# Kernel tuning notes

Measured on AMD Instinct MI355X. Metric: run time of the kernel, lower is better.

The kernel has to match this reference:

```python
"""Hybrid decoder block with parallel head groups (Hymba-style integration).

One layer, with every token mixer applied causally:
  adaLN(c) -> RMSNorm + shift/scale -> ONE combined input projection whose columns are
  partitioned between two head groups:
    group A (512 wide): HGRN2 gated linear recurrence with state expansion (4 heads,
             key/state dim 128, value dim 128), computed chunkwise, then per-head
             RMSNorm with a swish output gate
    group B (512 wide): Conformer convolution module (GLU -> causal depthwise conv
             of width 31 -> per-position group LayerNorm over 8 channel groups -> swish)
  -> concatenation over head groups -> ONE output projection -> adaLN gate -> residual add
  -> RMSNorm + shift/scale -> ConvGLU FFN (up-projection -> causal depthwise conv of
     width 3 on the gate branch -> GELU -> product with value branch -> down-projection)
  -> adaLN gate -> residual add
  -> final RMSNorm.
Inputs: x (BATCH, SEQ, D_MODEL), c (BATCH, D_MODEL), and the parameters below.
Output: (BATCH, SEQ, D_MODEL).
"""
import jax, jax.numpy as jnp
from jax import lax

D_MODEL = 1024
BATCH = 16
SEQ = 2048
DEPTH = 1

D_MIX = D_MODEL
HG_WIDTH = D_MIX // 2
CV_WIDTH = D_MIX - HG_WIDTH
HG_HEAD_K = 128
HG_HEADS = HG_WIDTH // HG_HEAD_K
HG_HEAD_V = HG_WIDTH // HG_HEADS
CHUNK = 64
CV_KERNEL = 31
CV_GROUPS = 8
FFN_KERNEL = 3
D_FF = 2752
N_MOD = 6
EPS = 1e-6
IN_COLS = 4 * HG_WIDTH + 2 * CV_WIDTH


def rms_norm(x, g):
    x32 = x.astype(jnp.float32)
    y = x32 * lax.rsqrt(jnp.mean(x32 * x32, axis=-1, keepdims=True) + EPS)
    return (y * g.astype(jnp.float32)).astype(x.dtype)


def causal_dwconv(u, w, b):
    kw = w.shape[0]
    y = lax.conv_general_dilated(
        u, w[:, None, :].astype(u.dtype), window_strides=(1,),
        padding=[(kw - 1, 0)], dimension_numbers=("NWC", "WIO", "NWC"),
        feature_group_count=u.shape[-1])
    return y + b.astype(u.dtype)


def hgrn2_recurrence(q, f_logit, i, lb):
    """q, f_logit: (B,T,H,K); i: (B,T,H,V); lb: (H,K) lower bound in (0,1).
    f_t = lb + (1-lb) sigmoid(f_logit_t); S_t = diag(f_t) S_{t-1} + (1-f_t) outer i_t;
    o_t = S_t^T q_t. Chunkwise: exact intra-chunk part plus carried inter-chunk state."""
    B, T, H, K = q.shape
    V = i.shape[-1]
    n = T // CHUNK
    q32 = q.astype(jnp.float32)
    lb32 = lb.astype(jnp.float32)
    f = lb32 + (1.0 - lb32) * jax.nn.sigmoid(f_logit.astype(jnp.float32))
    logf = jnp.log(f)
    k32 = 1.0 - f
    v32 = i.astype(jnp.float32)

    def to_chunks(a):
        return a.reshape(B, n, CHUNK, H, a.shape[-1]).transpose(1, 0, 3, 2, 4)

    mask = jnp.tril(jnp.ones((CHUNK, CHUNK), dtype=bool))[:, :, None]

    def step(S, inp):
        qc, kc, vc, gc = inp
        b = jnp.cumsum(gc, axis=2)
        o_inter = jnp.einsum('bhtk,bhkv->bhtv', qc * jnp.exp(b), S)
        diff = b[:, :, :, None, :] - b[:, :, None, :, :]
        decay = jnp.exp(jnp.where(mask, diff, -jnp.inf))
        A = jnp.einsum('bhtk,bhsk,bhtsk->bhts', qc, kc, decay)
        o = o_inter + jnp.einsum('bhts,bhsv->bhtv', A, vc)
        b_last = b[:, :, -1:, :]
        S_new = (jnp.exp(b_last[:, :, 0, :])[..., None] * S
                 + jnp.einsum('bhsk,bhsv->bhkv', kc * jnp.exp(b_last - b), vc))
        return S_new, o

    S0 = jnp.zeros((B, H, K, V), jnp.float32)
    _, o = lax.scan(step, S0, (to_chunks(q32), to_chunks(k32), to_chunks(v32), to_chunks(logf)))
    return o.transpose(1, 0, 3, 2, 4).reshape(B, T, H, V)


def setup_inputs(seed: int = 0) -> dict:
    key = jax.random.key(seed)
    ks = jax.random.split(key, 20)
    f32 = jnp.float32
    nrm = lambda k, s, sc: jax.random.normal(k, s, f32) * sc
    return {
        "x": nrm(ks[0], (BATCH, SEQ, D_MODEL), 1.0),
        "c": nrm(ks[1], (BATCH, D_MODEL), 1.0),
        "lb_table": 1.0 + nrm(ks[2], (DEPTH + 1, HG_WIDTH), 0.1),
        "w_ada": nrm(ks[3], (DEPTH, D_MODEL, N_MOD * D_MODEL), D_MODEL ** -0.5),
        "b_ada": nrm(ks[4], (DEPTH, N_MOD * D_MODEL), 0.01),
        "norm1_g": 1.0 + nrm(ks[5], (DEPTH, D_MODEL), 0.02),
        "w_in": nrm(ks[6], (DEPTH, D_MODEL, IN_COLS), D_MODEL ** -0.5),
        "hgrn_norm_g": 1.0 + nrm(ks[7], (DEPTH, HG_HEAD_V), 0.02),
        "conv_w": nrm(ks[8], (DEPTH, CV_KERNEL, CV_WIDTH), CV_KERNEL ** -0.5),
        "conv_b": nrm(ks[9], (DEPTH, CV_WIDTH), 0.01),
        "conv_norm_g": 1.0 + nrm(ks[10], (DEPTH, CV_WIDTH), 0.02),
        "conv_norm_b": nrm(ks[11], (DEPTH, CV_WIDTH), 0.01),
        "w_out": nrm(ks[12], (DEPTH, D_MIX, D_MODEL), D_MIX ** -0.5),
        "norm2_g": 1.0 + nrm(ks[13], (DEPTH, D_MODEL), 0.02),
        "w_gu": nrm(ks[14], (DEPTH, D_MODEL, 2 * D_FF), D_MODEL ** -0.5),
        "ffn_conv_w": nrm(ks[15], (DEPTH, FFN_KERNEL, D_FF), FFN_KERNEL ** -0.5),
        "ffn_conv_b": nrm(ks[16], (DEPTH, D_FF), 0.01),
        "w_down": nrm(ks[17], (DEPTH, D_FF, D_MODEL), D_FF ** -0.5),
        "final_norm_g": 1.0 + nrm(ks[18], (D_MODEL,), 0.02),
    }


def reference(x, c, lb_table, w_ada, b_ada, norm1_g, w_in, hgrn_norm_g, conv_w, conv_b,
              conv_norm_g, conv_norm_b, w_out, norm2_g, w_gu, ffn_conv_w, ffn_conv_b,
              w_down, final_norm_g):
    B, T, _ = x.shape
    dt = x.dtype
    lb_all = jnp.cumsum(jax.nn.softmax(lb_table.astype(jnp.float32), axis=0), axis=0)
    c_act = jax.nn.silu(c)
    h = x
    for l in range(DEPTH):
        mod = (c_act @ w_ada[l] + b_ada[l]).astype(dt)
        sh1, sc1, g1, sh2, sc2, g2 = [m[:, None, :] for m in jnp.split(mod, N_MOD, axis=-1)]

        u = rms_norm(h, norm1_g[l]) * (1 + sc1) + sh1
        z = u @ w_in[l]
        zq, zf, zi, zg, za, zb = jnp.split(z, 6, axis=-1)
        hs = lambda a: a.reshape(B, T, HG_HEADS, HG_HEAD_K)
        lb = lb_all[l].reshape(HG_HEADS, HG_HEAD_K)
        o = hgrn2_recurrence(hs(zq), hs(zf), zi.reshape(B, T, HG_HEADS, HG_HEAD_V), lb)
        o = o * lax.rsqrt(jnp.mean(o * o, axis=-1, keepdims=True) + EPS)
        o = o * hgrn_norm_g[l].astype(jnp.float32)
        o = o.reshape(B, T, HG_WIDTH).astype(dt) * jax.nn.silu(zg)
        v = za * jax.nn.sigmoid(zb)
        v = causal_dwconv(v, conv_w[l], conv_b[l])
        v32 = v.astype(jnp.float32).reshape(B, T, CV_GROUPS, CV_WIDTH // CV_GROUPS)
        mu = jnp.mean(v32, axis=-1, keepdims=True)
        var = jnp.mean(jnp.square(v32 - mu), axis=-1, keepdims=True)
        v32 = ((v32 - mu) * lax.rsqrt(var + EPS)).reshape(B, T, CV_WIDTH)
        v = (v32 * conv_norm_g[l] + conv_norm_b[l]).astype(dt)
        v = jax.nn.silu(v)
        mix = jnp.concatenate([o, v], axis=-1) @ w_out[l]
        h = h + g1 * mix

        u = rms_norm(h, norm2_g[l]) * (1 + sc2) + sh2
        gate, val = jnp.split(u @ w_gu[l], 2, axis=-1)
        gate = causal_dwconv(gate, ffn_conv_w[l], ffn_conv_b[l])
        y = (jax.nn.gelu(gate, approximate=False) * val) @ w_down[l]
        h = h + g2 * y
    return rms_norm(h, final_norm_g)
```

## Files before the change

kernel.hip:

```cpp
#include <hip/hip_runtime.h>
#include <hip/hip_cooperative_groups.h>
#include <cstdio>
#include <cstdint>
namespace cg = cooperative_groups;
namespace pg8 {
#define PG8_LAS __attribute__((address_space(3)))
typedef unsigned short bf16_t;
typedef short bf16x8 __attribute__((ext_vector_type(8)));
typedef float f32x4 __attribute__((ext_vector_type(4)));
typedef unsigned u32x4 __attribute__((ext_vector_type(4)));
constexpr int BM = 256, BK = 64, HALF = 128, HTB = HALF * BK * 2  , STAGE_BYTES = 8 * HTB, NXCD = 8, WGM = 8;

__host__ __device__ __forceinline__ int lds_byte(int r, int c) { const int st = (r >> 4) * 2 + (c >> 5), rr = r & 15, cc = c & 31, ob = rr * 64 + cc * 2; return st * 1024 + (ob ^ (((ob >> 9) & 1) << 5)); }
__host__ __device__ __forceinline__ void stage_rc(int b, int& R, int& C) { const int st = b / 1024, sb = b % 1024, swz = sb ^ (((sb >> 9) & 1) << 5); R = (st >> 1) * 16 + swz / 64; C = (st & 1) * 32 + (swz % 64) / 2; }
__host__ __device__ __forceinline__ int perm32(int rho) { const int n = rho >> 4, i = rho & 15; return 8 * (i >> 2) + 4 * n + (i & 3); }

struct Unit { int pm, pn; };
struct Gemm { const bf16_t* A; const bf16_t* Bt; int M, N, K; };

struct StaticOrder {
    int nM, nN, nwg, G, c;
    __host__ __device__ void init(int M, int N, int G_, int c_) { nM = M / BM; nN = N / BM; nwg = nM * nN; G = G_; c = c_; }
    __host__ __device__ bool next(int i, Unit& u) const {
        const long L = (long)i * G + c; if (L >= nwg) return false;
// ... 15 lines not shown
    f32x2 e; e.x = __builtin_amdgcn_exp2f(s.x); e.y = __builtin_amdgcn_exp2f(s.y);
    const f32x2 m = v * (q * e), r = v - m;
    f32x2 o; o.x = v.x < 0.f ? m.x : r.x; o.y = v.y < 0.f ? m.y : r.y; return o;
}
__device__ __forceinline__ float sigm(float x) { return 1.0f / (1.0f + __expf(-x)); }
__device__ __forceinline__ u32x4 pack8(const f32x4 v0, const f32x4 v1) { u32x4 w; w.x = cvt_pk_bf16(v0[0], v0[1]); w.y = cvt_pk_bf16(v0[2], v0[3]); w.z = cvt_pk_bf16(v1[0], v1[1]); w.w = cvt_pk_bf16(v1[2], v1[3]); return w; }

struct EpiPlain {
    static constexpr bool PERM = true, AFTER_DRAIN = false;
    bf16_t* O; int ldc;
    __device__ __forceinline__ void operator()(const f32x4 (&acc)[2][2][4][2], const Unit& u, int wr, int wc, int fr, int fq) const {
        const int row0 = u.pm * BM + wr * 64 + fr, col0 = u.pn * BM + wc * 32 + 8 * fq;
#pragma unroll
        for (int ai = 0; ai < 2; ++ai)
#pragma unroll
            for (int m = 0; m < 4; ++m) { bf16_t* rowp = O + (size_t)(row0 + ai * HALF + m * 16) * ldc + col0;
#pragma unroll
                for (int bj = 0; bj < 2; ++bj) *(u32x4*)(rowp + bj * HALF) = pack8(acc[ai][bj][m][0], acc[ai][bj][m][1]); }
    }
};

struct EpiIn {
    static constexpr bool PERM = true, AFTER_DRAIN = false;
    unsigned char* base0; const float* lbt;
    __device__ __forceinline__ void operator()(const f32x4 (&acc)[2][2][4][2], const Unit& u, int wr, int wc, int fr, int fq) const {
        const int row0 = u.pm * BM + wr * 64 + fr; const int sec = u.pn >> 1;
        if (sec == 0 || sec == 2 || sec == 3) {
            bf16_t* base = (bf16_t*)(base0 + (size_t)(sec == 0 ? 0 : sec - 1) * (32u << 20));
            const int col0 = (u.pn & 1) * BM + wc * 32 + 8 * fq;
#pragma unroll
            for (int ai = 0; ai < 2; ++ai)
#pragma unroll
                for (int m = 0; m < 4; ++m) { bf16_t* rowp = base + (size_t)(row0 + ai * HALF + m * 16) * 512 + col0;
#pragma unroll
                    for (int bj = 0; bj < 2; ++bj) { f32x4 v0 = acc[ai][bj][m][0], v1 = acc[ai][bj][m][1];
                        if (sec == 3) {
#pragma unroll
                            for (int e = 0; e < 4; ++e) { v0[e] = v0[e] * sigm(v0[e]); v1[e] = v1[e] * sigm(v1[e]); } }
                        *(u32x4*)(rowp + bj * HALF) = pack8(v0, v1); } }
        } else if (sec == 1) {
            const int col0 = (u.pn & 1) * BM + wc * 32 + 8 * fq;
            f32x4 lb[2][2];
#pragma unroll
            for (int bj = 0; bj < 2; ++bj)
#pragma unroll
                for (int n = 0; n < 2; ++n) { const f32x4 t0 = *(const f32x4*)(lbt + col0 + bj * HALF + 4 * n), t1 = *(const f32x4*)(lbt + 512 + col0 + bj * HALF + 4 * n);
#pragma unroll
                    for (int e = 0; e < 4; ++e) lb[bj][n][e] = 1.0f / (1.0f + __expf(t1[e] - t0[e])); }
#pragma unroll
            for (int ai = 0; ai < 2; ++ai)
#pragma unroll
                for (int m = 0; m < 4; ++m) { float* rowp = (float*)(base0 + (size_t)(128u << 20)) + (size_t)(row0 + ai * HALF + m * 16) * 512 + col0;
#pragma unroll
                    for (int bj = 0; bj < 2; ++bj)
#pragma unroll
                        for (int n = 0; n < 2; ++n) { f32x4 v = acc[ai][bj][m][n], o;
#pragma unroll
                            for (int e = 0; e < 4; ++e) o[e] = __logf(lb[bj][n][e] + (1.0f - lb[bj][n][e]) * sigm(v[e]));
                            *(f32x4*)(rowp + bj * HALF + 4 * n) = o; } }
        } else {
            const int col0 = (u.pn - 8) * HALF + wc * 32 + 8 * fq;
// ... 358 lines not shown
    f32x4 sc[4], sf[4];
#pragma unroll
    for (int j = 0; j < 4; ++j) { sc[j] = *(const LAS f32x4*)(scl + 4 * lane + 256 * j); sf[j] = *(const LAS f32x4*)(sft + 4 * lane + 256 * j); }
    for (int m = row_lo + wave; m < row_hi; m += NWAVES) {
        const f32x4* xr = (const f32x4*)(in + (size_t)m * D) + lane;
        f32x4 v[4]; float s = 0.f;
#pragma unroll
        for (int j = 0; j < 4; ++j) { v[j] = xr[64 * j]; s += (v[j].x * v[j].x + v[j].y * v[j].y) + (v[j].z * v[j].z + v[j].w * v[j].w); }
        const float rstd = rsqrtf(wave_sum(s) * (1.f / D) + EPS);
        v2u* o8 = (v2u*)(out + (size_t)m * D) + lane;
#pragma unroll
        for (int j = 0; j < 4; ++j) { const f32x4 y = v[j] * rstd * sc[j] + sf[j]; v2u w; w.x = cvt_pk_bf16(y.x, y.y); w.y = cvt_pk_bf16(y.z, y.w); o8[64 * j] = w; }
    }
}

namespace hg {
constexpr int QE_OFF = 0, KE_OFF = 17408, KET_OFF = 34816, V_OFF = 53248, A_OFF = 70656, SB_OFF = 79872, TOT_OFF = 114688, EBL_OFF = 118784, SS_OFF = 119296;
constexpr int RS = 136, RT = 72;
}
#define MFMA32(a, b, c) __builtin_amdgcn_mfma_f32_32x32x16_bf16(a, b, c, 0, 0, 0)
#define OPQ(v) asm volatile("" : "+v"(v))
#define LDSR(T, off) (*(const LAS T*)(lds + (off)))
#define LDSW(T, off) (*(LAS T*)(lds + (off)))
__device__ __forceinline__ void hgrn_unit(LAS unsigned char* lds, int b, int h, const bf16* Q, const float* LOGF, const bf16* I, const bf16* G, const float* normg, bf16* MIX, int tid) {
    using namespace hg;
    const int w = __builtin_amdgcn_readfirstlane(tid >> 6), lane = tid & 63, l31 = lane & 31, hi = lane >> 5;
    const int bt = w & 1, bv = w >> 1, k0 = 2 * lane;
    unsigned qe_w = QE_OFF + ((8 * w) * RS + k0) * 2, ket_w = KET_OFF + (k0 * RT + 8 * w) * 2, v_w = V_OFF + ((tid >> 4) * RS + (tid & 15) * 8) * 2;
    unsigned a_rd_ke = KE_OFF + ((32 * (w & 1) + l31) * RS + 8 * hi) * 2, a_rd_qe = QE_OFF + ((32 * (w >> 1) + l31) * RS + 8 * hi) * 2;
    unsigned o_rd_qe = QE_OFF + ((32 * bt + l31) * RS + 8 * hi) * 2, o_rd_sb = SB_OFF + ((32 * bv + l31) * RS + 8 * hi) * 2;
    unsigned v_rd = V_OFF + ((8 * hi) * RS + 32 * bv + l31) * 2, a_rd = A_OFF + ((32 * bt + l31) * RT + 8 * hi) * 2, ket_rd = KET_OFF + ((64 * (w & 1) + l31) * RT + 8 * hi) * 2;
    unsigned a_wr = A_OFF + ((32 * (w >> 1) + l31) * RT + 32 * (w & 1) + 4 * hi) * 2, sb_wr = SB_OFF + ((32 * bv + l31) * RS + 64 * (w & 1) + 4 * hi) * 2;
    unsigned ebl_rd = EBL_OFF + (64 * (w & 1) + 4 * hi) * 4, ss_wr = SS_OFF + (bv * 64 + 32 * bt + l31) * 4, ss_rd = SS_OFF + (32 * bt + l31) * 4, tot_rd = TOT_OFF + k0 * 4;
    OPQ(qe_w); OPQ(ket_w); OPQ(v_w); OPQ(a_rd_ke); OPQ(a_rd_qe); OPQ(o_rd_qe); OPQ(o_rd_sb); OPQ(v_rd); OPQ(a_rd); OPQ(ket_rd); OPQ(a_wr); OPQ(sb_wr); OPQ(ebl_rd); OPQ(ss_wr); OPQ(ss_rd); OPQ(tot_rd);
    __syncthreads();
    for (int e = tid; e < 128 * RS * 2 / 16; e += NT) LDSW(v4u, SB_OFF + e * 16) = (v4u){0u, 0u, 0u, 0u};
    f32x16 S0, S1;
#pragma unroll
    for (int r = 0; r < 16; ++r) { S0[r] = 0.f; S1[r] = 0.f; }
    const size_t rowb = (size_t)b * SEQ;
    const float* lfp = LOGF + (rowb + 8 * w) * 512 + 128 * h + k0;
    const bf16* qp = Q + (rowb + 8 * w) * 512 + 128 * h + k0;
    const bf16* vp = I + (rowb + (tid >> 4)) * 512 + 128 * h + (tid & 15) * 8;
    const bf16* gp = G + (rowb + 32 * bt + l31) * 512 + 128 * h + 32 * bv + 4 * hi;
    bf16* op = MIX + (rowb + 32 * bt + l31) * 1024 + 128 * h + 32 * bv + 4 * hi;
    const float* ngp = normg + 32 * bv + 4 * hi;

    f32x2 lf[8]; unsigned qq[8]; v4u vv[2];
#pragma unroll
    for (int i = 0; i < 8; ++i) { lf[i] = *(const f32x2*)(lfp + (size_t)i * 512); qq[i] = *(const unsigned*)(qp + (size_t)i * 512); }
#pragma unroll
    for (int j = 0; j < 2; ++j) vv[j] = *(const v4u*)(vp + (size_t)(32 * j) * 512);
    { float t0 = 0.f, t1 = 0.f;
#pragma unroll
      for (int i = 0; i < 8; ++i) { t0 += lf[i].x; t1 += lf[i].y; }
      LDSW(f32x2, tot_rd + w * 512) = (f32x2){t0, t1}; }
    __syncthreads();
#pragma unroll 1
    for (int c = 0; c < SEQ / 64; ++c) {
        float run0 = 0.f, run1 = 0.f;
#pragma unroll
        for (int w2 = 0; w2 < 7; ++w2) if (w2 < w) { const f32x2 t = LDSR(f32x2, tot_rd + w2 * 512); run0 += t.x; run1 += t.y; }
        unsigned kep[8];
#pragma unroll
        for (int i = 0; i < 8; ++i) {
            run0 += lf[i].x; run1 += lf[i].y;
            const float f0 = __expf(lf[i].x), f1 = __expf(lf[i].y);
            const float e0 = __expf(run0), e1 = __expf(run1), n0 = __expf(fminf(-run0, 80.f)), n1 = __expf(fminf(-run1, 80.f));
            const unsigned qe = cvt_pk_bf16(bflo(qq[i]) * e0, bfhi(qq[i]) * e1);
            kep[i] = cvt_pk_bf16((1.f - f0) * n0, (1.f - f1) * n1);
            LDSW(unsigned, qe_w + i * RS * 2) = qe;
            LDSW(unsigned, qe_w + (KE_OFF - QE_OFF) + i * RS * 2) = kep[i];
            if (i == 7 && w == 7) LDSW(f32x2, tot_rd + (EBL_OFF - TOT_OFF)) = (f32x2){e0, e1};
        }
        { v4u k0v, k1v;
          k0v.x = (kep[0] & 0xffffu) | (kep[1] << 16); k0v.y = (kep[2] & 0xffffu) | (kep[3] << 16); k0v.z = (kep[4] & 0xffffu) | (kep[5] << 16); k0v.w = (kep[6] & 0xffffu) | (kep[7] << 16);
          k1v.x = (kep[0] >> 16) | (kep[1] & 0xffff0000u); k1v.y = (kep[2] >> 16) | (kep[3] & 0xffff0000u); k1v.z = (kep[4] >> 16) | (kep[5] & 0xffff0000u); k1v.w = (kep[6] >> 16) | (kep[7] & 0xffff0000u);
          LDSW(v4u, ket_w) = k0v; LDSW(v4u, ket_w + RT * 2) = k1v; }
#pragma unroll
        for (int j = 0; j < 2; ++j) LDSW(v4u, v_w + j * 32 * RS * 2) = vv[j];
        if (c + 1 < SEQ / 64) {
#pragma unroll
            for (int i = 0; i < 8; ++i) { lf[i] = *(const f32x2*)(lfp + (size_t)(64 * (c + 1) + i) * 512); qq[i] = *(const unsigned*)(qp + (size_t)(64 * (c + 1) + i) * 512); }
#pragma unroll
            for (int j = 0; j < 2; ++j) vv[j] = *(const v4u*)(vp + (size_t)(64 * (c + 1) + 32 * j) * 512);
        }
        __syncthreads();
        if (w < 4) {
            f32x16 a;
#pragma unroll
            for (int r = 0; r < 16; ++r) a[r] = 0.f;
#pragma unroll
            for (int ks = 0; ks < 8; ++ks) { const bf16x8 ka = LDSR(bf16x8, a_rd_ke + 32 * ks); const bf16x8 qb = LDSR(bf16x8, a_rd_qe + 32 * ks); a = MFMA32(ka, qb, a); }
            const int t = 32 * (w >> 1) + l31, sb0 = 32 * (w & 1) + 4 * hi;
#pragma unroll
            for (int j = 0; j < 4; ++j) { const int s0 = sb0 + 8 * j; v2u pk;
                pk.x = cvt_pk_bf16(s0 <= t ? a[4 * j] : 0.f, s0 + 1 <= t ? a[4 * j + 1] : 0.f); pk.y = cvt_pk_bf16(s0 + 2 <= t ? a[4 * j + 2] : 0.f, s0 + 3 <= t ? a[4 * j + 3] : 0.f);
                LDSW(v2u, a_wr + 16 * j) = pk; }
        }
        f32x16 OT;
#pragma unroll
        for (int r = 0; r < 16; ++r) OT[r] = 0.f;
#pragma unroll
        for (int ks = 0; ks < 8; ++ks) { const bf16x8 sa = LDSR(bf16x8, o_rd_sb + 32 * ks); const bf16x8 qb = LDSR(bf16x8, o_rd_qe + 32 * ks); OT = MFMA32(sa, qb, OT); }
        __syncthreads();
#pragma unroll
        for (int ks = 0; ks < 4; ++ks) {
            bf16x8 vf;
#pragma unroll
            for (int j = 0; j < 8; ++j) vf[j] = LDSR(short, v_rd + (16 * ks + j) * RS * 2);
            const bf16x8 ab = LDSR(bf16x8, a_rd + 32 * ks);
            OT = MFMA32(vf, ab, OT);
            const bf16x8 k0f = LDSR(bf16x8, ket_rd + 32 * ks), k1f = LDSR(bf16x8, ket_rd + 32 * RT * 2 + 32 * ks);
            S0 = MFMA32(k0f, vf, S0); S1 = MFMA32(k1f, vf, S1);
        }
#pragma unroll
        for (int j = 0; j < 4; ++j) {
            const f32x4 ea = LDSR(f32x4, ebl_rd + 32 * j), eb = LDSR(f32x4, ebl_rd + 128 + 32 * j);
#pragma unroll
            for (int e = 0; e < 4; ++e) { S0[4 * j + e] *= ea[e]; S1[4 * j + e] *= eb[e]; }
            v2u pa, pb; pa.x = cvt_pk_bf16(S0[4 * j], S0[4 * j + 1]); pa.y = cvt_pk_bf16(S0[4 * j + 2], S0[4 * j + 3]); pb.x = cvt_pk_bf16(S1[4 * j], S1[4 * j + 1]); pb.y = cvt_pk_bf16(S1[4 * j + 2], S1[4 * j + 3]);
            LDSW(v2u, sb_wr + 16 * j) = pa; LDSW(v2u, sb_wr + 64 + 16 * j) = pb;
        }
        { float ss = 0.f;
#pragma unroll
          for (int r = 0; r < 16; ++r) ss += OT[r] * OT[r];
          ss += __shfl_xor(ss, 32);
          if (hi == 0) LDSW(float, ss_wr) = ss; }
        if (c + 1 < SEQ / 64) { float t0 = 0.f, t1 = 0.f;
#pragma unroll
            for (int i = 0; i < 8; ++i) { t0 += lf[i].x; t1 += lf[i].y; }
            LDSW(f32x2, tot_rd + w * 512) = (f32x2){t0, t1}; }
        v2u gg[4];
#pragma unroll
        for (int j = 0; j < 4; ++j) gg[j] = *(const v2u*)(gp + (size_t)(64 * c) * 512 + 8 * j);
        __syncthreads();
        { const float ssum = (LDSR(float, ss_rd) + LDSR(float, ss_rd + 256)) + (LDSR(float, ss_rd + 512) + LDSR(float, ss_rd + 768)); const float rstd = rsqrtf(ssum * (1.f / 128.f) + EPS);
#pragma unroll
          for (int j = 0; j < 4; ++j) { v2u pk; const f32x4 ng = *(const f32x4*)(ngp + 8 * j);
              pk.x = cvt_pk_bf16(OT[4 * j] * rstd * ng[0] * bflo(gg[j].x), OT[4 * j + 1] * rstd * ng[1] * bfhi(gg[j].x));
              pk.y = cvt_pk_bf16(OT[4 * j + 2] * rstd * ng[2] * bflo(gg[j].y), OT[4 * j + 3] * rstd * ng[3] * bfhi(gg[j].y));
              *(v2u*)(op + (size_t)(64 * c) * 1024 + 8 * j) = pk; } }
    }
}

__device__ __forceinline__ void conv_unit(int unit, const bf16* VG, const float* cw, const float* cb, const float* cng, const float* cnb, bf16* MIX, int lane) {
    const int tr = unit & 15, g = (unit >> 4) & 7, b = unit >> 7;
    const int c = 64 * g + lane, t0 = 128 * tr;
    float wt[31];
#pragma unroll
    for (int j = 0; j < 31; ++j) wt[j] = cw[j * 512 + c];
    const float bias = cb[c], gam = cng[c], bet = cnb[c];
    const bf16* vp = VG + (size_t)b * SEQ * 512 + c;
    bf16* op = MIX + (size_t)b * SEQ * 1024 + 512 + c;
    float win[38];
#pragma unroll
    for (int i = 0; i < 30; ++i) { const int t = t0 - 30 + i; win[i] = t >= 0 ? bflo((unsigned)vp[(size_t)t * 512]) : 0.f; }
    for (int blk = 0; blk < 16; ++blk) {
        const int tb = t0 + 8 * blk;
#pragma unroll
        for (int i = 0; i < 8; ++i) win[30 + i] = bflo((unsigned)vp[(size_t)(tb + i) * 512]);
#pragma unroll
        for (int o = 0; o < 8; ++o) {
            float y = bias;
#pragma unroll
            for (int j = 0; j < 31; ++j) y += wt[j] * win[o + j];
            const float mean = wave_sum(y) * (1.f / 64.f), d = y - mean, var = wave_sum(d * d) * (1.f / 64.f);
            const float yn = d * rsqrtf(var + EPS) * gam + bet, r = yn * sigm(yn);
            op[(size_t)(tb + o) * 1024] = (bf16)(cvt_pk_bf16(r, 0.f) & 0xffffu);
        }
#pragma unroll
        for (int i = 0; i < 30; ++i) win[i] = win[i + 8];
    }
}

__device__ __forceinline__ void ffn_fixup(const float* SIDE, bf16* ACT, const float* fcw, const float* fcb, int tid, int G) {
    constexpr int NCO = DFFP / 8, NITEMS = (M / 64) * 2 * NCO;
    for (int it = blockIdx.x * NT + tid; it < NITEMS; it += G * NT) {
        const int co = it % NCO, sr = it / NCO, r = sr & 1, st = sr >> 1, j0 = 8 * co;
        bf16* ap = ACT + (size_t)(64 * st + r) * DFFP + j0;
        if (j0 >= DFF) { *(v4u*)ap = (v4u){0u, 0u, 0u, 0u}; continue; }
        const bool first = (st & 31) == 0;
        const float* s0 = SIDE + (size_t)(st * 6) * DFFP + j0; const float* sp = SIDE + (size_t)((first ? st : st - 1) * 6) * DFFP + j0;
        float o[8];
#pragma unroll
        for (int h4 = 0; h4 < 2; ++h4) {
            const f32x4 g0 = *(const f32x4*)(s0 + (size_t)r * DFFP + 4 * h4), vl = *(const f32x4*)(s0 + (size_t)(4 + r) * DFFP + 4 * h4);
            f32x4 g1, g2; const f32x4 z = {0.f, 0.f, 0.f, 0.f};
            const f32x4 t62 = first ? z : *(const f32x4*)(sp + (size_t)2 * DFFP + 4 * h4), t63 = first ? z : *(const f32x4*)(sp + (size_t)3 * DFFP + 4 * h4);
            if (r == 0) { g1 = t63; g2 = t62; } else { g1 = *(const f32x4*)(s0 + 4 * h4); g2 = t63; }
            const f32x4 w0 = *(const f32x4*)(fcw + j0 + 4 * h4), w1 = *(const f32x4*)(fcw + DFF + j0 + 4 * h4), w2 = *(const f32x4*)(fcw + 2 * DFF + j0 + 4 * h4), bb = *(const f32x4*)(fcb + j0 + 4 * h4);
// ... 2 lines not shown
        }
        v4u pk; pk.x = cvt_pk_bf16(o[0], o[1]); pk.y = cvt_pk_bf16(o[2], o[3]); pk.z = cvt_pk_bf16(o[4], o[5]); pk.w = cvt_pk_bf16(o[6], o[7]);
        *(v4u*)ap = pk;
    }
}

struct Args { const float* in[19]; float* out; unsigned char* ws; int ph_lo, ph_hi; };
#define PHASE_IDS() int tid = threadIdx.x; asm volatile("" : "+v"(tid)); const int lane = tid & 63, wave = __builtin_amdgcn_readfirstlane(tid >> 6); (void)lane; (void)wave; \
    unsigned char* ws = args.ws; asm volatile("" : "+s"(ws))
__global__ void __launch_bounds__(NT, 2) fwd_mega(Args args) {
    extern __shared__ __attribute__((aligned(16))) unsigned char lds_raw[];
    LAS unsigned char* lds = (LAS unsigned char*)lds_raw;
    cg::grid_group grid = cg::this_grid();
    const int G = gridDim.x;
    const int lo = args.ph_lo, hi = args.ph_hi;
    if (threadIdx.x < 2) ((volatile LAS unsigned*)(lds + XB_LDS_OFF))[threadIdx.x] = 0u;
    __syncthreads();
    const XcdBarrier bar = xcd_barrier_post((unsigned*)args.ws, (volatile LAS unsigned*)(lds + XB_LDS_OFF));
#ifndef PROBE_PHASE
#define PROBE_PHASE -1
#endif
#define IN(k) (lo <= (k) && (k) < hi)
#define REP(k) _Pragma("unroll 1") for (int rep_ = 0; rep_ < ((k) == PROBE_PHASE ? 2 : 1); ++rep_, ((k) == PROBE_PHASE && rep_ == 1) ? grid.sync() : (void)0)
#define SEAM(k) do { if (IN(k) && IN((k) + 1)) { if ((k) == 0) grid.sync(); else xcd_barrier(bar); } } while (0)
    const int RPB = M / G, row_lo = blockIdx.x * RPB, row_hi = row_lo + RPB, bat = row_lo / SEQ;
    LAS float* scl = (LAS float*)(lds); LAS float* sft = (LAS float*)(lds + 4096);

    REP(0) if (IN(0)) { PHASE_IDS();
        Ptrs P;
        P.x = args.in[0]; P.c = args.in[1]; P.lbt = args.in[2]; P.w_ada = args.in[3]; P.b_ada = args.in[4]; P.n1g = args.in[5]; P.w_in = args.in[6]; P.hng = args.in[7]; P.cw = args.in[8]; P.cb = args.in[9];
        P.cng = args.in[10]; P.cnb = args.in[11]; P.w_out = args.in[12]; P.n2g = args.in[13]; P.w_gu = args.in[14]; P.fcw = args.in[15]; P.fcb = args.in[16]; P.w_dn = args.in[17]; P.fng = args.in[18];
        P.out = args.out; P.ws = ws;
        p0_prologue(P, lds, tid, G); } SEAM(0);

    REP(1) if (IN(1)) { PHASE_IDS();
        float* MOD = (float*)(ws + WS_MOD); const float* MODP = (const float*)(ws + WS_MODP); const float* b_ada = args.in[4]; const float* n1g = args.in[5];
        for (int it = blockIdx.x * NT + tid; it < BATCH * NMOD; it += G * NT) { const int b = it / NMOD, j = it % NMOD; float s = b_ada[j];
            for (int kc = 0; kc < 16; ++kc) s += MODP[(size_t)(kc * 16 + b) * NMOD + j];
            MOD[it] = s; }
        for (int e = tid; e < 2048; e += NT) { const int j = e;
            float s = b_ada[j];
            for (int kc = 0; kc < 16; ++kc) s += MODP[(size_t)(kc * 16 + bat) * NMOD + j];
            if (j < 1024) sft[j] = s; else scl[j - 1024] = n1g[j - 1024] * (1.f + s); }
        __syncthreads();
        modnorm_rows(args.in[0], (bf16*)(ws + WS_U), row_lo, row_hi, scl, sft, wave, lane);
        __syncthreads();
    } SEAM(1);

    REP(2) if (IN(2)) { PHASE_IDS();
        pg8::Gemm g{(const bf16*)(ws + WS_U), (const bf16*)(ws + WS_WIN), M, NIN, D}; pg8::StaticOrder S; S.init(M, NIN, G, (int)blockIdx.x);
        pg8::EpiIn E{ws + WS_Q, args.in[2]};
        pg8::gemm_phase<pg8::EpiIn, pg8::StaticOrder, true, true>(lds, g, S, E);
    } SEAM(2);

    REP(3) if (IN(3)) { PHASE_IDS();
        bf16 *Qb = (bf16*)(ws + WS_Q), *Ib = (bf16*)(ws + WS_I), *Gb = (bf16*)(ws + WS_G), *VG = (bf16*)(ws + WS_VG), *MIX = (bf16*)(ws + WS_MIX); const float* LOGF = (const float*)(ws + WS_LOGF);
        const int NH = G >= 128 ? 64 : (G > 1 ? G / 2 : 1);
        if ((int)blockIdx.x < NH) { for (int u = blockIdx.x; u < BATCH * 4; u += NH) hgrn_unit(lds, u >> 2, u & 3, Qb, LOGF, Ib, Gb, args.in[7], MIX, tid); }
        if ((int)blockIdx.x >= NH || G == 1) { const int nb = G == 1 ? 1 : G - NH, bi = G == 1 ? 0 : blockIdx.x - NH;
            for (int u = bi * NWAVES + wave; u < BATCH * 8 * 16; u += nb * NWAVES) conv_unit(u, VG, args.in[8], args.in[9], args.in[10], args.in[11], MIX, lane); }
        __syncthreads();
    } SEAM(3);

    REP(4) if (IN(4)) { PHASE_IDS();
        pg8::Gemm g{(const bf16*)(ws + WS_MIX), (const bf16*)(ws + WS_WOUT), M, D, D}; pg8::StaticOrder S; S.init(M, D, G, (int)blockIdx.x);
        pg8::EpiRes E{args.in[0], args.out, (const float*)(ws + WS_MOD) + 2 * D};
        pg8::gemm_phase<pg8::EpiRes, pg8::StaticOrder, true, true>(lds, g, S, E);
    } SEAM(4);

    REP(5) if (IN(5)) { PHASE_IDS();
        const float* MOD = (const float*)(ws + WS_MOD); const float* n2g = args.in[13];
        for (int e = tid; e < 1024; e += NT) { sft[e] = MOD[(size_t)bat * NMOD + 3 * D + e]; scl[e] = n2g[e] * (1.f + MOD[(size_t)bat * NMOD + 4 * D + e]); }
        __syncthreads();
        modnorm_rows(args.out, (bf16*)(ws + WS_U), row_lo, row_hi, scl, sft, wave, lane);
// ... 63 lines not shown
```

Measured before the change: 1.249 ms.

## Double-buffer HGRN2 chunk loop, fold norm gain into GEMM epilogue, DPP conv stats

The HGRN2 chunk loop is split into a helper called twice per iteration on ping-pong register sets, so q/log-f/i loads are fetched two chunks ahead and the gate one chunk ahead. The per-position exp/neg-exp is replaced by a running product with a reciprocal. Full __syncthreads become raw LDS-wait plus s_barrier, and the HGRN RMSNorm gain is moved into the input-GEMM epilogue's swish-gate columns. The conformer conv unit now prefetches the next 8 rows, uses a one-pass mean/variance with DPP wave sums, and the phase-0 seam uses the XCD barrier instead of grid.sync. These changes aim to hide global load latency and cut synchronization and reduction cost, at the risk of more register pressure and slightly different numerics from the running product and one-pass variance.

```diff
diff --git a/kernel.hip b/kernel.hip
--- a/kernel.hip
+++ b/kernel.hip
@@ -61,12 +61,14 @@
 
 struct EpiIn {
     static constexpr bool PERM = true, AFTER_DRAIN = false;
-    unsigned char* base0; const float* lbt;
+    unsigned char* base0; const float* lbt; const float* hng;
     __device__ __forceinline__ void operator()(const f32x4 (&acc)[2][2][4][2], const Unit& u, int wr, int wc, int fr, int fq) const {
         const int row0 = u.pm * BM + wr * 64 + fr; const int sec = u.pn >> 1;
         if (sec == 0 || sec == 2 || sec == 3) {
             bf16_t* base = (bf16_t*)(base0 + (size_t)(sec == 0 ? 0 : sec - 1) * (32u << 20));
             const int col0 = (u.pn & 1) * BM + wc * 32 + 8 * fq;
+            f32x4 n0 = {1.f, 1.f, 1.f, 1.f}, n1 = n0;
+            if (sec == 3) { n0 = *(const f32x4*)(hng + wc * 32 + 8 * fq); n1 = *(const f32x4*)(hng + wc * 32 + 8 * fq + 4); }
 #pragma unroll
             for (int ai = 0; ai < 2; ++ai)
 #pragma unroll
@@ -75,7 +77,7 @@
                     for (int bj = 0; bj < 2; ++bj) { f32x4 v0 = acc[ai][bj][m][0], v1 = acc[ai][bj][m][1];
                         if (sec == 3) {
 #pragma unroll
-                            for (int e = 0; e < 4; ++e) { v0[e] = v0[e] * sigm(v0[e]); v1[e] = v1[e] * sigm(v1[e]); } }
+                            for (int e = 0; e < 4; ++e) { v0[e] = v0[e] * sigm(v0[e]) * n0[e]; v1[e] = v1[e] * sigm(v1[e]) * n1[e]; } }
                         *(u32x4*)(rowp + bj * HALF) = pack8(v0, v1); } }
         } else if (sec == 1) {
             const int col0 = (u.pn & 1) * BM + wc * 32 + 8 * fq;
@@ -480,128 +482,168 @@
 #define OPQ(v) asm volatile("" : "+v"(v))
 #define LDSR(T, off) (*(const LAS T*)(lds + (off)))
 #define LDSW(T, off) (*(LAS T*)(lds + (off)))
+#define LDS_BAR() do { asm volatile("s_waitcnt lgkmcnt(0)" ::: "memory"); __builtin_amdgcn_s_barrier(); asm volatile("" ::: "memory"); } while (0)
+struct HgCtx {
+    unsigned qe_w, ket_w, v_w, laneA, laneB, v_rd, a_wr, sb_wr, ebl_rd, ss_wr, ss_rd, tot_rd;
+    unsigned a_rd_ke_u, a_rd_qe_u, o_rd_qe_u, o_rd_sb_u, a_rd_u, ket_rd_u;
+    const float* lfp; const bf16* qp; const bf16* vp; const bf16* gp; bf16* op;
+    unsigned lf_o, q_o, v_o, g_o, o_o;
+    int w, l31, hi;
+};
+__device__ __forceinline__ void hg_chunk(LAS unsigned char* lds, const HgCtx& X, int c, f32x2 (&lf)[8], unsigned (&qq)[8], v4u (&vv)[2], const f32x2 (&lfn)[8], const v2u (&gg)[4], v2u (&ggn)[4], f32x16& S0, f32x16& S1) {
+    using namespace hg;
+    const int w = X.w;
+    float run0 = 0.f, run1 = 0.f;
+    { f32x2 t[7];
+#pragma unroll
+      for (int w2 = 0; w2 < 7; ++w2) t[w2] = LDSR(f32x2, X.tot_rd + w2 * 512);
+#pragma unroll
+      for (int w2 = 0; w2 < 7; ++w2) { run0 += w2 < w ? t[w2].x : 0.f; run1 += w2 < w ? t[w2].y : 0.f; } }
+    unsigned kep[8];
+    float e0 = __expf(run0), e1 = __expf(run1);
+#pragma unroll
+    for (int i = 0; i < 8; ++i) {
+        const float f0 = __expf(lf[i].x), f1 = __expf(lf[i].y);
+        e0 *= f0; e1 *= f1;
+        const float n0 = __builtin_amdgcn_rcpf(fmaxf(e0, 1e-30f)), n1 = __builtin_amdgcn_rcpf(fmaxf(e1, 1e-30f));
+        const unsigned qe = cvt_pk_bf16(bflo(qq[i]) * e0, bfhi(qq[i]) * e1);
+        kep[i] = cvt_pk_bf16((1.f - f0) * n0, (1.f - f1) * n1);
+        LDSW(unsigned, X.qe_w + i * RS * 2) = qe;
+        LDSW(unsigned, X.qe_w + (KE_OFF - QE_OFF) + i * RS * 2) = kep[i];
+        if (i == 7 && w == 7) LDSW(f32x2, X.tot_rd + (EBL_OFF - TOT_OFF)) = (f32x2){e0, e1};
+    }
+    { v4u k0v, k1v;
+      k0v.x = (kep[0] & 0xffffu) | (kep[1] << 16); k0v.y = (kep[2] & 0xffffu) | (kep[3] << 16); k0v.z = (kep[4] & 0xffffu) | (kep[5] << 16); k0v.w = (kep[6] & 0xffffu) | (kep[7] << 16);
+      k1v.x = (kep[0] >> 16) | (kep[1] & 0xffff0000u); k1v.y = (kep[2] >> 16) | (kep[3] & 0xffff0000u); k1v.z = (kep[4] >> 16) | (kep[5] & 0xffff0000u); k1v.w = (kep[6] >> 16) | (kep[7] & 0xffff0000u);
+      LDSW(v4u, X.ket_w) = k0v; LDSW(v4u, X.ket_w + RT * 2) = k1v; }
+#pragma unroll
+    for (int j = 0; j < 2; ++j) LDSW(v4u, X.v_w + j * 32 * RS * 2) = vv[j];
+    if (c + 2 < SEQ / 64) {
+#pragma unroll
+        for (int i = 0; i < 8; ++i) { lf[i] = *(const f32x2*)((const char*)(X.lfp + (size_t)(64 * (c + 2) + i) * 512) + X.lf_o); qq[i] = *(const unsigned*)((const char*)(X.qp + (size_t)(64 * (c + 2) + i) * 512) + X.q_o); }
+#pragma unroll
+        for (int j = 0; j < 2; ++j) vv[j] = *(const v4u*)((const char*)(X.vp + (size_t)(64 * (c + 2) + 32 * j) * 512) + X.v_o);
+    }
+    if (c + 1 < SEQ / 64) {
+#pragma unroll
+        for (int j = 0; j < 4; ++j) ggn[j] = *(const v2u*)((const char*)(X.gp + (size_t)(64 * (c + 1)) * 512 + 8 * j) + X.g_o);
+    }
+    LDS_BAR();
+    if (w < 4) {
+        f32x16 a;
+#pragma unroll
+        for (int r = 0; r < 16; ++r) a[r] = 0.f;
+#pragma unroll
+        for (int kb = 0; kb < 8; kb += 4) { bf16x8 ka[4], qa[4];
+#pragma unroll
+            for (int ks = 0; ks < 4; ++ks) { ka[ks] = LDSR(bf16x8, X.a_rd_ke_u + X.laneA + 32 * (kb + ks)); qa[ks] = LDSR(bf16x8, X.a_rd_qe_u + X.laneA + 32 * (kb + ks)); }
+#pragma unroll
+            for (int ks = 0; ks < 4; ++ks) a = MFMA32(ka[ks], qa[ks], a); }
+        const int t = 32 * (w >> 1) + X.l31, sb0 = 32 * (w & 1) + 4 * X.hi;
+#pragma unroll
+        for (int j = 0; j < 4; ++j) { const int s0 = sb0 + 8 * j; v2u pk;
+            pk.x = cvt_pk_bf16(s0 <= t ? a[4 * j] : 0.f, s0 + 1 <= t ? a[4 * j + 1] : 0.f); pk.y = cvt_pk_bf16(s0 + 2 <= t ? a[4 * j + 2] : 0.f, s0 + 3 <= t ? a[4 * j + 3] : 0.f);
+            LDSW(v2u, X.a_wr + 16 * j) = pk; }
+    }
+    f32x16 OT;
+#pragma unroll
+    for (int r = 0; r < 16; ++r) OT[r] = 0.f;
+#pragma unroll
+    for (int kb = 0; kb < 8; kb += 4) { bf16x8 sa[4], qb[4];
+#pragma unroll
+      for (int ks = 0; ks < 4; ++ks) { sa[ks] = LDSR(bf16x8, X.o_rd_sb_u + X.laneA + 32 * (kb + ks)); qb[ks] = LDSR(bf16x8, X.o_rd_qe_u + X.laneA + 32 * (kb + ks)); }
+#pragma unroll
+      for (int ks = 0; ks < 4; ++ks) OT = MFMA32(sa[ks], qb[ks], OT); }
+    LDS_BAR();
+#pragma unroll
+    for (int kb = 0; kb < 4; kb += 2) { bf16x8 vf[2], ab[2], k0f[2], k1f[2];
+#pragma unroll
+      for (int ks = 0; ks < 2; ++ks) {
+#pragma unroll
+          for (int j = 0; j < 8; ++j) vf[ks][j] = LDSR(short, X.v_rd + (16 * (kb + ks) + j) * RS * 2);
+          ab[ks] = LDSR(bf16x8, X.a_rd_u + X.laneB + 32 * (kb + ks)); k0f[ks] = LDSR(bf16x8, X.ket_rd_u + X.laneB + 32 * (kb + ks)); k1f[ks] = LDSR(bf16x8, X.ket_rd_u + X.laneB + 32 * RT * 2 + 32 * (kb + ks)); }
+#pragma unroll
+      for (int ks = 0; ks < 2; ++ks) { OT = MFMA32(vf[ks], ab[ks], OT); S0 = MFMA32(k0f[ks], vf[ks], S0); S1 = MFMA32(k1f[ks], vf[ks], S1); } }
+    { f32x4 ea[4], eb[4];
+#pragma unroll
+      for (int j = 0; j < 4; ++j) { ea[j] = LDSR(f32x4, X.ebl_rd + 32 * j); eb[j] = LDSR(f32x4, X.ebl_rd + 128 + 32 * j); }
+#pragma unroll
+      for (int j = 0; j < 4; ++j) {
+#pragma unroll
+        for (int e = 0; e < 4; ++e) { S0[4 * j + e] *= ea[j][e]; S1[4 * j + e] *= eb[j][e]; }
+        v2u pa, pb; pa.x = cvt_pk_bf16(S0[4 * j], S0[4 * j + 1]); pa.y = cvt_pk_bf16(S0[4 * j + 2], S0[4 * j + 3]); pb.x = cvt_pk_bf16(S1[4 * j], S1[4 * j + 1]); pb.y = cvt_pk_bf16(S1[4 * j + 2], S1[4 * j + 3]);
+        LDSW(v2u, X.sb_wr + 16 * j) = pa; LDSW(v2u, X.sb_wr + 64 + 16 * j) = pb; } }
+    { float ss = 0.f;
+#pragma unroll
+      for (int r = 0; r < 16; ++r) ss += OT[r] * OT[r];
+      ss += __shfl_xor(ss, 32);
+      if (X.hi == 0) LDSW(float, X.ss_wr) = ss; }
+    if (c + 1 < SEQ / 64) { float t0 = 0.f, t1 = 0.f;
+#pragma unroll
+        for (int i = 0; i < 8; ++i) { t0 += lfn[i].x; t1 += lfn[i].y; }
+        LDSW(f32x2, X.tot_rd + w * 512) = (f32x2){t0, t1}; }
+    LDS_BAR();
+    { const float ssum = (LDSR(float, X.ss_rd) + LDSR(float, X.ss_rd + 256)) + (LDSR(float, X.ss_rd + 512) + LDSR(float, X.ss_rd + 768)); const float rstd = rsqrtf(ssum * (1.f / 128.f) + EPS);
+#pragma unroll
+      for (int j = 0; j < 4; ++j) { v2u pk;
+          pk.x = cvt_pk_bf16(OT[4 * j] * rstd * bflo(gg[j].x), OT[4 * j + 1] * rstd * bfhi(gg[j].x));
+          pk.y = cvt_pk_bf16(OT[4 * j + 2] * rstd * bflo(gg[j].y), OT[4 * j + 3] * rstd * bfhi(gg[j].y));
+          *(v2u*)((char*)(X.op + (size_t)(64 * c) * 1024 + 8 * j) + X.o_o) = pk; } }
+}
 __device__ __forceinline__ void hgrn_unit(LAS unsigned char* lds, int b, int h, const bf16* Q, const float* LOGF, const bf16* I, const bf16* G, const float* normg, bf16* MIX, int tid) {
     using namespace hg;
     const int w = __builtin_amdgcn_readfirstlane(tid >> 6), lane = tid & 63, l31 = lane & 31, hi = lane >> 5;
     const int bt = w & 1, bv = w >> 1, k0 = 2 * lane;
-    unsigned qe_w = QE_OFF + ((8 * w) * RS + k0) * 2, ket_w = KET_OFF + (k0 * RT + 8 * w) * 2, v_w = V_OFF + ((tid >> 4) * RS + (tid & 15) * 8) * 2;
-    unsigned a_rd_ke = KE_OFF + ((32 * (w & 1) + l31) * RS + 8 * hi) * 2, a_rd_qe = QE_OFF + ((32 * (w >> 1) + l31) * RS + 8 * hi) * 2;
-    unsigned o_rd_qe = QE_OFF + ((32 * bt + l31) * RS + 8 * hi) * 2, o_rd_sb = SB_OFF + ((32 * bv + l31) * RS + 8 * hi) * 2;
-    unsigned v_rd = V_OFF + ((8 * hi) * RS + 32 * bv + l31) * 2, a_rd = A_OFF + ((32 * bt + l31) * RT + 8 * hi) * 2, ket_rd = KET_OFF + ((64 * (w & 1) + l31) * RT + 8 * hi) * 2;
-    unsigned a_wr = A_OFF + ((32 * (w >> 1) + l31) * RT + 32 * (w & 1) + 4 * hi) * 2, sb_wr = SB_OFF + ((32 * bv + l31) * RS + 64 * (w & 1) + 4 * hi) * 2;
-    unsigned ebl_rd = EBL_OFF + (64 * (w & 1) + 4 * hi) * 4, ss_wr = SS_OFF + (bv * 64 + 32 * bt + l31) * 4, ss_rd = SS_OFF + (32 * bt + l31) * 4, tot_rd = TOT_OFF + k0 * 4;
-    OPQ(qe_w); OPQ(ket_w); OPQ(v_w); OPQ(a_rd_ke); OPQ(a_rd_qe); OPQ(o_rd_qe); OPQ(o_rd_sb); OPQ(v_rd); OPQ(a_rd); OPQ(ket_rd); OPQ(a_wr); OPQ(sb_wr); OPQ(ebl_rd); OPQ(ss_wr); OPQ(ss_rd); OPQ(tot_rd);
+    HgCtx X;
+    X.w = w; X.l31 = l31; X.hi = hi;
+    X.qe_w = QE_OFF + ((8 * w) * RS + k0) * 2; X.ket_w = KET_OFF + (k0 * RT + 8 * w) * 2; X.v_w = V_OFF + ((tid >> 4) * RS + (tid & 15) * 8) * 2;
+    X.laneA = (l31 * RS + 8 * hi) * 2; X.laneB = (l31 * RT + 8 * hi) * 2;
+    X.a_rd_ke_u = KE_OFF + (32 * (w & 1)) * RS * 2; X.a_rd_qe_u = QE_OFF + (32 * (w >> 1)) * RS * 2; X.o_rd_qe_u = QE_OFF + (32 * bt) * RS * 2; X.o_rd_sb_u = SB_OFF + (32 * bv) * RS * 2;
+    X.a_rd_u = A_OFF + (32 * bt) * RT * 2; X.ket_rd_u = KET_OFF + (64 * (w & 1)) * RT * 2;
+    X.v_rd = V_OFF + ((8 * hi) * RS + 32 * bv + l31) * 2;
+    X.a_wr = A_OFF + ((32 * (w >> 1) + l31) * RT + 32 * (w & 1) + 4 * hi) * 2; X.sb_wr = SB_OFF + ((32 * bv + l31) * RS + 64 * (w & 1) + 4 * hi) * 2;
+    X.ebl_rd = EBL_OFF + (64 * (w & 1) + 4 * hi) * 4; X.ss_wr = SS_OFF + (bv * 64 + 32 * bt + l31) * 4; X.ss_rd = SS_OFF + (32 * bt + l31) * 4; X.tot_rd = TOT_OFF + k0 * 4;
+    OPQ(X.qe_w); OPQ(X.ket_w); OPQ(X.v_w); OPQ(X.laneA); OPQ(X.laneB); OPQ(X.v_rd); OPQ(X.a_wr); OPQ(X.sb_wr); OPQ(X.ebl_rd); OPQ(X.ss_wr); OPQ(X.ss_rd); OPQ(X.tot_rd);
     __syncthreads();
     for (int e = tid; e < 128 * RS * 2 / 16; e += NT) LDSW(v4u, SB_OFF + e * 16) = (v4u){0u, 0u, 0u, 0u};
     f32x16 S0, S1;
 #pragma unroll
     for (int r = 0; r < 16; ++r) { S0[r] = 0.f; S1[r] = 0.f; }
     const size_t rowb = (size_t)b * SEQ;
-    const float* lfp = LOGF + (rowb + 8 * w) * 512 + 128 * h + k0;
-    const bf16* qp = Q + (rowb + 8 * w) * 512 + 128 * h + k0;
-    const bf16* vp = I + (rowb + (tid >> 4)) * 512 + 128 * h + (tid & 15) * 8;
-    const bf16* gp = G + (rowb + 32 * bt + l31) * 512 + 128 * h + 32 * bv + 4 * hi;
-    bf16* op = MIX + (rowb + 32 * bt + l31) * 1024 + 128 * h + 32 * bv + 4 * hi;
-    const float* ngp = normg + 32 * bv + 4 * hi;
-
-    f32x2 lf[8]; unsigned qq[8]; v4u vv[2];
-#pragma unroll
-    for (int i = 0; i < 8; ++i) { lf[i] = *(const f32x2*)(lfp + (size_t)i * 512); qq[i] = *(const unsigned*)(qp + (size_t)i * 512); }
-#pragma unroll
-    for (int j = 0; j < 2; ++j) vv[j] = *(const v4u*)(vp + (size_t)(32 * j) * 512);
+    X.lfp = LOGF + (rowb + 8 * w) * 512 + 128 * h; X.lf_o = k0 * 4;
+    X.qp = Q + (rowb + 8 * w) * 512 + 128 * h; X.q_o = k0 * 2;
+    X.vp = I + rowb * 512 + 128 * h; X.v_o = ((tid >> 4) * 512 + (tid & 15) * 8) * 2;
+    X.gp = G + (rowb + 32 * bt) * 512 + 128 * h + 32 * bv; X.g_o = (l31 * 512 + 4 * hi) * 2;
+    X.op = MIX + (rowb + 32 * bt) * 1024 + 128 * h + 32 * bv; X.o_o = (l31 * 1024 + 4 * hi) * 2;
+    OPQ(X.lf_o); OPQ(X.q_o); OPQ(X.v_o); OPQ(X.g_o); OPQ(X.o_o);
+
+    f32x2 lfA[8], lfB[8]; unsigned qqA[8], qqB[8]; v4u vvA[2], vvB[2];
+#pragma unroll
+    for (int i = 0; i < 8; ++i) { lfA[i] = *(const f32x2*)((const char*)(X.lfp + (size_t)i * 512) + X.lf_o); qqA[i] = *(const unsigned*)((const char*)(X.qp + (size_t)i * 512) + X.q_o);
+                                  lfB[i] = *(const f32x2*)((const char*)(X.lfp + (size_t)(64 + i) * 512) + X.lf_o); qqB[i] = *(const unsigned*)((const char*)(X.qp + (size_t)(64 + i) * 512) + X.q_o); }
+#pragma unroll
+    for (int j = 0; j < 2; ++j) { vvA[j] = *(const v4u*)((const char*)(X.vp + (size_t)(32 * j) * 512) + X.v_o); vvB[j] = *(const v4u*)((const char*)(X.vp + (size_t)(64 + 32 * j) * 512) + X.v_o); }
+    v2u ggA[4], ggB[4];
+#pragma unroll
+    for (int j = 0; j < 4; ++j) { ggA[j] = *(const v2u*)((const char*)(X.gp + 8 * j) + X.g_o); ggB[j] = ggA[j]; }
     { float t0 = 0.f, t1 = 0.f;
 #pragma unroll
-      for (int i = 0; i < 8; ++i) { t0 += lf[i].x; t1 += lf[i].y; }
-      LDSW(f32x2, tot_rd + w * 512) = (f32x2){t0, t1}; }
+      for (int i = 0; i < 8; ++i) { t0 += lfA[i].x; t1 += lfA[i].y; }
+      LDSW(f32x2, X.tot_rd + w * 512) = (f32x2){t0, t1}; }
     __syncthreads();
 #pragma unroll 1
-    for (int c = 0; c < SEQ / 64; ++c) {
-        float run0 = 0.f, run1 = 0.f;
-#pragma unroll
-        for (int w2 = 0; w2 < 7; ++w2) if (w2 < w) { const f32x2 t = LDSR(f32x2, tot_rd + w2 * 512); run0 += t.x; run1 += t.y; }
-        unsigned kep[8];
-#pragma unroll
-        for (int i = 0; i < 8; ++i) {
-            run0 += lf[i].x; run1 += lf[i].y;
-            const float f0 = __expf(lf[i].x), f1 = __expf(lf[i].y);
-            const float e0 = __expf(run0), e1 = __expf(run1), n0 = __expf(fminf(-run0, 80.f)), n1 = __expf(fminf(-run1, 80.f));
-            const unsigned qe = cvt_pk_bf16(bflo(qq[i]) * e0, bfhi(qq[i]) * e1);
-            kep[i] = cvt_pk_bf16((1.f - f0) * n0, (1.f - f1) * n1);
-            LDSW(unsigned, qe_w + i * RS * 2) = qe;
-            LDSW(unsigned, qe_w + (KE_OFF - QE_OFF) + i * RS * 2) = kep[i];
-            if (i == 7 && w == 7) LDSW(f32x2, tot_rd + (EBL_OFF - TOT_OFF)) = (f32x2){e0, e1};
-        }
-        { v4u k0v, k1v;
-          k0v.x = (kep[0] & 0xffffu) | (kep[1] << 16); k0v.y = (kep[2] & 0xffffu) | (kep[3] << 16); k0v.z = (kep[4] & 0xffffu) | (kep[5] << 16); k0v.w = (kep[6] & 0xffffu) | (kep[7] << 16);
-          k1v.x = (kep[0] >> 16) | (kep[1] & 0xffff0000u); k1v.y = (kep[2] >> 16) | (kep[3] & 0xffff0000u); k1v.z = (kep[4] >> 16) | (kep[5] & 0xffff0000u); k1v.w = (kep[6] >> 16) | (kep[7] & 0xffff0000u);
-          LDSW(v4u, ket_w) = k0v; LDSW(v4u, ket_w + RT * 2) = k1v; }
-#pragma unroll
-        for (int j = 0; j < 2; ++j) LDSW(v4u, v_w + j * 32 * RS * 2) = vv[j];
-        if (c + 1 < SEQ / 64) {
-#pragma unroll
-            for (int i = 0; i < 8; ++i) { lf[i] = *(const f32x2*)(lfp + (size_t)(64 * (c + 1) + i) * 512); qq[i] = *(const unsigned*)(qp + (size_t)(64 * (c + 1) + i) * 512); }
-#pragma unroll
-            for (int j = 0; j < 2; ++j) vv[j] = *(const v4u*)(vp + (size_t)(64 * (c + 1) + 32 * j) * 512);
-        }
-        __syncthreads();
-        if (w < 4) {
-            f32x16 a;
-#pragma unroll
-            for (int r = 0; r < 16; ++r) a[r] = 0.f;
-#pragma unroll
-            for (int ks = 0; ks < 8; ++ks) { const bf16x8 ka = LDSR(bf16x8, a_rd_ke + 32 * ks); const bf16x8 qb = LDSR(bf16x8, a_rd_qe + 32 * ks); a = MFMA32(ka, qb, a); }
-            const int t = 32 * (w >> 1) + l31, sb0 = 32 * (w & 1) + 4 * hi;
-#pragma unroll
-            for (int j = 0; j < 4; ++j) { const int s0 = sb0 + 8 * j; v2u pk;
-                pk.x = cvt_pk_bf16(s0 <= t ? a[4 * j] : 0.f, s0 + 1 <= t ? a[4 * j + 1] : 0.f); pk.y = cvt_pk_bf16(s0 + 2 <= t ? a[4 * j + 2] : 0.f, s0 + 3 <= t ? a[4 * j + 3] : 0.f);
-                LDSW(v2u, a_wr + 16 * j) = pk; }
-        }
-        f32x16 OT;
-#pragma unroll
-        for (int r = 0; r < 16; ++r) OT[r] = 0.f;
-#pragma unroll
-        for (int ks = 0; ks < 8; ++ks) { const bf16x8 sa = LDSR(bf16x8, o_rd_sb + 32 * ks); const bf16x8 qb = LDSR(bf16x8, o_rd_qe + 32 * ks); OT = MFMA32(sa, qb, OT); }
-        __syncthreads();
-#pragma unroll
-        for (int ks = 0; ks < 4; ++ks) {
-            bf16x8 vf;
-#pragma unroll
-            for (int j = 0; j < 8; ++j) vf[j] = LDSR(short, v_rd + (16 * ks + j) * RS * 2);
-            const bf16x8 ab = LDSR(bf16x8, a_rd + 32 * ks);
-            OT = MFMA32(vf, ab, OT);
-            const bf16x8 k0f = LDSR(bf16x8, ket_rd + 32 * ks), k1f = LDSR(bf16x8, ket_rd + 32 * RT * 2 + 32 * ks);
-            S0 = MFMA32(k0f, vf, S0); S1 = MFMA32(k1f, vf, S1);
-        }
-#pragma unroll
-        for (int j = 0; j < 4; ++j) {
-            const f32x4 ea = LDSR(f32x4, ebl_rd + 32 * j), eb = LDSR(f32x4, ebl_rd + 128 + 32 * j);
-#pragma unroll
-            for (int e = 0; e < 4; ++e) { S0[4 * j + e] *= ea[e]; S1[4 * j + e] *= eb[e]; }
-            v2u pa, pb; pa.x = cvt_pk_bf16(S0[4 * j], S0[4 * j + 1]); pa.y = cvt_pk_bf16(S0[4 * j + 2], S0[4 * j + 3]); pb.x = cvt_pk_bf16(S1[4 * j], S1[4 * j + 1]); pb.y = cvt_pk_bf16(S1[4 * j + 2], S1[4 * j + 3]);
-            LDSW(v2u, sb_wr + 16 * j) = pa; LDSW(v2u, sb_wr + 64 + 16 * j) = pb;
-        }
-        { float ss = 0.f;
-#pragma unroll
-          for (int r = 0; r < 16; ++r) ss += OT[r] * OT[r];
-          ss += __shfl_xor(ss, 32);
-          if (hi == 0) LDSW(float, ss_wr) = ss; }
-        if (c + 1 < SEQ / 64) { float t0 = 0.f, t1 = 0.f;
-#pragma unroll
-            for (int i = 0; i < 8; ++i) { t0 += lf[i].x; t1 += lf[i].y; }
-            LDSW(f32x2, tot_rd + w * 512) = (f32x2){t0, t1}; }
-        v2u gg[4];
-#pragma unroll
-        for (int j = 0; j < 4; ++j) gg[j] = *(const v2u*)(gp + (size_t)(64 * c) * 512 + 8 * j);
-        __syncthreads();
-        { const float ssum = (LDSR(float, ss_rd) + LDSR(float, ss_rd + 256)) + (LDSR(float, ss_rd + 512) + LDSR(float, ss_rd + 768)); const float rstd = rsqrtf(ssum * (1.f / 128.f) + EPS);
-#pragma unroll
-          for (int j = 0; j < 4; ++j) { v2u pk; const f32x4 ng = *(const f32x4*)(ngp + 8 * j);
-              pk.x = cvt_pk_bf16(OT[4 * j] * rstd * ng[0] * bflo(gg[j].x), OT[4 * j + 1] * rstd * ng[1] * bfhi(gg[j].x));
-              pk.y = cvt_pk_bf16(OT[4 * j + 2] * rstd * ng[2] * bflo(gg[j].y), OT[4 * j + 3] * rstd * ng[3] * bfhi(gg[j].y));
-              *(v2u*)(op + (size_t)(64 * c) * 1024 + 8 * j) = pk; } }
-    }
-}
-
+    for (int c = 0; c < SEQ / 64; c += 2) {
+        hg_chunk(lds, X, c, lfA, qqA, vvA, lfB, ggA, ggB, S0, S1);
+        hg_chunk(lds, X, c + 1, lfB, qqB, vvB, lfA, ggB, ggA, S0, S1);
+    }
+}
+
+#define DPP_ADD(v, ctrl) v += __int_as_float(__builtin_amdgcn_update_dpp(0, __float_as_int(v), ctrl, 0xF, 0xF, false))
+__device__ __forceinline__ float wave_sum_dpp(float v) {
+    DPP_ADD(v, 0xB1); DPP_ADD(v, 0x4E); DPP_ADD(v, 0x141); DPP_ADD(v, 0x140);
+    const int iv = __float_as_int(v);
+    return (__int_as_float(__builtin_amdgcn_readlane(iv, 0)) + __int_as_float(__builtin_amdgcn_readlane(iv, 16))) + (__int_as_float(__builtin_amdgcn_readlane(iv, 32)) + __int_as_float(__builtin_amdgcn_readlane(iv, 48)));
+}
 __device__ __forceinline__ void conv_unit(int unit, const bf16* VG, const float* cw, const float* cb, const float* cng, const float* cnb, bf16* MIX, int lane) {
     const int tr = unit & 15, g = (unit >> 4) & 7, b = unit >> 7;
     const int c = 64 * g + lane, t0 = 128 * tr;
@@ -611,20 +653,32 @@
     const float bias = cb[c], gam = cng[c], bet = cnb[c];
     const bf16* vp = VG + (size_t)b * SEQ * 512 + c;
     bf16* op = MIX + (size_t)b * SEQ * 1024 + 512 + c;
-    float win[38];
+    float win[38]; bf16 nxt[8];
 #pragma unroll
     for (int i = 0; i < 30; ++i) { const int t = t0 - 30 + i; win[i] = t >= 0 ? bflo((unsigned)vp[(size_t)t * 512]) : 0.f; }
+#pragma unroll
+    for (int i = 0; i < 8; ++i) nxt[i] = vp[(size_t)(t0 + i) * 512];
+#pragma unroll 1
     for (int blk = 0; blk < 16; ++blk) {
         const int tb = t0 + 8 * blk;
 #pragma unroll
-        for (int i = 0; i < 8; ++i) win[30 + i] = bflo((unsigned)vp[(size_t)(tb + i) * 512]);
+        for (int i = 0; i < 8; ++i) win[30 + i] = bflo((unsigned)nxt[i]);
+        if (blk + 1 < 16) {
+#pragma unroll
+            for (int i = 0; i < 8; ++i) nxt[i] = vp[(size_t)(tb + 8 + i) * 512];
+        }
+        float y[8], s1[8], s2[8];
+#pragma unroll
+        for (int o = 0; o < 8; ++o) { float a = bias;
+#pragma unroll
+            for (int j = 0; j < 31; ++j) a += wt[j] * win[o + j];
+            y[o] = a; }
+#pragma unroll
+        for (int o = 0; o < 8; ++o) { s1[o] = wave_sum_dpp(y[o]); s2[o] = wave_sum_dpp(y[o] * y[o]); }
 #pragma unroll
         for (int o = 0; o < 8; ++o) {
-            float y = bias;
-#pragma unroll
-            for (int j = 0; j < 31; ++j) y += wt[j] * win[o + j];
-            const float mean = wave_sum(y) * (1.f / 64.f), d = y - mean, var = wave_sum(d * d) * (1.f / 64.f);
-            const float yn = d * rsqrtf(var + EPS) * gam + bet, r = yn * sigm(yn);
+            const float mean = s1[o] * (1.f / 64.f), var = fmaxf(s2[o] * (1.f / 64.f) - mean * mean, 0.f);
+            const float yn = (y[o] - mean) * rsqrtf(var + EPS) * gam + bet, r = yn * sigm(yn);
             op[(size_t)(tb + o) * 1024] = (bf16)(cvt_pk_bf16(r, 0.f) & 0xffffu);
         }
 #pragma unroll
@@ -673,7 +727,7 @@
 #endif
 #define IN(k) (lo <= (k) && (k) < hi)
 #define REP(k) _Pragma("unroll 1") for (int rep_ = 0; rep_ < ((k) == PROBE_PHASE ? 2 : 1); ++rep_, ((k) == PROBE_PHASE && rep_ == 1) ? grid.sync() : (void)0)
-#define SEAM(k) do { if (IN(k) && IN((k) + 1)) { if ((k) == 0) grid.sync(); else xcd_barrier(bar); } } while (0)
+#define SEAM(k) do { if (IN(k) && IN((k) + 1)) { if (args.ph_hi > N_PHASES) grid.sync(); else xcd_barrier(bar); } } while (0)
     const int RPB = M / G, row_lo = blockIdx.x * RPB, row_hi = row_lo + RPB, bat = row_lo / SEQ;
     LAS float* scl = (LAS float*)(lds); LAS float* sft = (LAS float*)(lds + 4096);
 
@@ -700,7 +754,7 @@
 
     REP(2) if (IN(2)) { PHASE_IDS();
         pg8::Gemm g{(const bf16*)(ws + WS_U), (const bf16*)(ws + WS_WIN), M, NIN, D}; pg8::StaticOrder S; S.init(M, NIN, G, (int)blockIdx.x);
-        pg8::EpiIn E{ws + WS_Q, args.in[2]};
+        pg8::EpiIn E{ws + WS_Q, args.in[2], args.in[7]};
         pg8::gemm_phase<pg8::EpiIn, pg8::StaticOrder, true, true>(lds, g, S, E);
     } SEAM(2);
 
```

After: 1.200 ms. -3.8%, faster.
